# Kernel optimization log

Measured on AMD Instinct MI355X. Metric: run time of the kernel, lower is better.

Reference implementation:

```python
import math
import jax, jax.numpy as jnp
from jax import lax
import numpy as np

D_MODEL = 1024
BATCH = 16
SEQ = 2048
DEPTH = 4

ROPE_THETA = 10000.0
QBLOCK = 128
NORM_EPS = 1e-6
NEG_INF = -1e30

MLA_HEADS = 8
MLA_Q_LORA = 384
MLA_KV_LORA = 256
MLA_NOPE = 64
MLA_ROPE = 32
MLA_V = 64
SWA_HEADS = 8
SWA_KV_HEADS = 2
SWA_HD = 64
SWA_WINDOW = 128
DIFF_HEADS = 4
DIFF_HD = 64
FOX_HEADS = 8
FOX_HD = 64
FORGET_BIAS_MEAN = 3.0

EVEN_WIDTH = MLA_HEADS * MLA_V + SWA_HEADS * SWA_HD
ODD_WIDTH = DIFF_HEADS * 2 * DIFF_HD + FOX_HEADS * FOX_HD
EVEN_SPLITS = [MLA_Q_LORA, MLA_KV_LORA, MLA_ROPE, SWA_HEADS * SWA_HD,
               SWA_KV_HEADS * SWA_HD, SWA_KV_HEADS * SWA_HD, EVEN_WIDTH]
ODD_SPLITS = [DIFF_HEADS * 2 * DIFF_HD, DIFF_HEADS * 2 * DIFF_HD, DIFF_HEADS * 2 * DIFF_HD,
              FOX_HEADS * FOX_HD, FOX_HEADS * FOX_HD, FOX_HEADS * FOX_HD, FOX_HEADS, ODD_WIDTH]
EVEN_IN = sum(EVEN_SPLITS)
ODD_IN = sum(ODD_SPLITS)


def rmsnorm(x, g):
    xf = x.astype(jnp.float32)
    y = xf * lax.rsqrt(jnp.mean(xf * xf, axis=-1, keepdims=True) + NORM_EPS)
    return (y * g.astype(jnp.float32)).astype(x.dtype)


def split_cols(z, sizes):
    offs = [int(o) for o in np.cumsum(sizes)[:-1]]
    return jnp.split(z, offs, axis=-1)


def rope_tables(seq, dim):
    inv = 1.0 / (ROPE_THETA ** (jnp.arange(0, dim, 2, dtype=jnp.float32) / dim))
    ang = jnp.arange(seq, dtype=jnp.float32)[:, None] * inv[None, :]
    return jnp.cos(ang), jnp.sin(ang)


def apply_rope(x, cos, sin):
    half = x.shape[-1] // 2
    x1, x2 = x[..., :half], x[..., half:]
    c = cos[None, :, None, :].astype(x.dtype)
    s = sin[None, :, None, :].astype(x.dtype)
    return jnp.concatenate([x1 * c - x2 * s, x2 * c + x1 * s], axis=-1)


def causal_block_mask(blk, seq):
    t = blk * QBLOCK + jnp.arange(QBLOCK)
    return jnp.arange(seq)[None, :] <= t[:, None]


def sweep_query_blocks(block_fn, q_arrays):
    b, s = q_arrays[0].shape[0], q_arrays[0].shape[1]
    nblk = s // QBLOCK

    def to_blocks(a):
        return jnp.moveaxis(a.reshape(b, nblk, QBLOCK, *a.shape[2:]), 1, 0)

    xs = (jnp.arange(nblk), tuple(to_blocks(a) for a in q_arrays))
    out = lax.map(lambda args: block_fn(args[0], *args[1]), xs)
    out = jnp.moveaxis(out, 0, 1)
    return out.reshape(b, s, *out.shape[3:])


def mla_attention(q_nope, q_rope, k_nope, k_rope, v):
    seq = k_nope.shape[1]
    scale = (MLA_NOPE + MLA_ROPE) ** -0.5

    def block(blk, qn, qr):
        s = jnp.einsum('bqhd,bkhd->bhqk', qn, k_nope) + jnp.einsum('bqhr,bkr->bhqk', qr, k_rope)
        s = jnp.where(causal_block_mask(blk, seq), s.astype(jnp.float32) * scale, NEG_INF)
        p = jax.nn.softmax(s, axis=-1).astype(v.dtype)
        return jnp.einsum('bhqk,bkhd->bqhd', p, v)

    return sweep_query_blocks(block, (q_nope, q_rope))


def swa_sink_attention(q, k, v, sinks):
    b, s, h, d = q.shape
    kvh = k.shape[2]
    g = h // kvh
    w = SWA_WINDOW
    n = s // w
    qb = q.reshape(b, n, w, kvh, g, d)

    def band(a):
        ap = jnp.pad(a, ((0, 0), (w, 0), (0, 0), (0, 0))).reshape(b, n + 1, w, kvh, d)
        return jnp.concatenate([ap[:, :-1], ap[:, 1:]], axis=2)

    kb, vb = band(k), band(v)
    sc = jnp.einsum('bnqkgd,bnjkd->bnkgqj', qb, kb).astype(jnp.float32) * (d ** -0.5)
    qpos = (jnp.arange(n) * w)[:, None, None] + jnp.arange(w)[None, :, None]
    kpos = (jnp.arange(n) * w - w)[:, None, None] + jnp.arange(2 * w)[None, None, :]
    mask = (kpos <= qpos) & (qpos - kpos < w) & (kpos >= 0)
    sc = jnp.where(mask[None, :, None, None], sc, NEG_INF)
    sink = jnp.broadcast_to(sinks.astype(jnp.float32).reshape(1, 1, kvh, g, 1, 1), sc.shape[:-1] + (1,))
    p = jax.nn.softmax(jnp.concatenate([sc, sink], axis=-1), axis=-1)[..., :-1].astype(v.dtype)
    o = jnp.einsum('bnkgqj,bnjkd->bnqkgd', p, vb)
    return o.reshape(b, s, h, d)


def diff_attention(q1, q2, k1, k2, v, lam):
    seq = k1.shape[1]
    scale = DIFF_HD ** -0.5

    def block(blk, a, c):
        mask = causal_block_mask(blk, seq)
        s1 = jnp.where(mask, jnp.einsum('bqhd,bkhd->bhqk', a, k1).astype(jnp.float32) * scale, NEG_INF)
        s2 = jnp.where(mask, jnp.einsum('bqhd,bkhd->bhqk', c, k2).astype(jnp.float32) * scale, NEG_INF)
        p = (jax.nn.softmax(s1, axis=-1) - lam * jax.nn.softmax(s2, axis=-1)).astype(v.dtype)
        return jnp.einsum('bhqk,bkhe->bqhe', p, v)

    return sweep_query_blocks(block, (q1, q2))


def forgetting_attention(q, k, v, fcum):
    seq = k.shape[1]
    scale = FOX_HD ** -0.5
    f_key = jnp.transpose(fcum, (0, 2, 1))

    def block(blk, qb, fq):
        s = jnp.einsum('bqhd,bkhd->bhqk', qb, k).astype(jnp.float32) * scale
        s = s + jnp.transpose(fq, (0, 2, 1))[..., None] - f_key[:, :, None, :]
        s = jnp.where(causal_block_mask(blk, seq), s, NEG_INF)
        p = jax.nn.softmax(s, axis=-1).astype(v.dtype)
        return jnp.einsum('bhqk,bkhd->bqhd', p, v)

    return sweep_query_blocks(block, (q, fcum))


def even_mixer(h, w_in, q_norm, kv_norm, w_uq, w_ukv, sinks, w_out, rope_lat, rope_head):
    b, s, _ = h.shape
    z = h @ w_in
    z_cq, z_ckv, z_kr, z_sq, z_sk, z_sv, z_gate = split_cols(z, EVEN_SPLITS)
    cos_r, sin_r = rope_lat
    cos_h, sin_h = rope_head
    q = (rmsnorm(z_cq, q_norm) @ w_uq).reshape(b, s, MLA_HEADS, MLA_NOPE + MLA_ROPE)
    q_nope = q[..., :MLA_NOPE]
    q_rope = apply_rope(q[..., MLA_NOPE:], cos_r, sin_r)
    kv = (rmsnorm(z_ckv, kv_norm) @ w_ukv).reshape(b, s, MLA_HEADS, MLA_NOPE + MLA_V)
    k_nope = kv[..., :MLA_NOPE]
    v_mla = kv[..., MLA_NOPE:]
    k_rope = apply_rope(z_kr[:, :, None, :], cos_r, sin_r)[:, :, 0, :]
    o_mla = mla_attention(q_nope, q_rope, k_nope, k_rope, v_mla).reshape(b, s, MLA_HEADS * MLA_V)
    q_s = apply_rope(z_sq.reshape(b, s, SWA_HEADS, SWA_HD), cos_h, sin_h)
    k_s = apply_rope(z_sk.reshape(b, s, SWA_KV_HEADS, SWA_HD), cos_h, sin_h)
    v_s = z_sv.reshape(b, s, SWA_KV_HEADS, SWA_HD)
    o_swa = swa_sink_attention(q_s, k_s, v_s, sinks).reshape(b, s, SWA_HEADS * SWA_HD)
    o = jnp.concatenate([o_mla, o_swa], axis=-1) * jax.nn.silu(z_gate)
    return o @ w_out


def odd_mixer(h, w_in, forget_bias, lam_p, subln, w_out, rope_head, layer):
    b, s, _ = h.shape
    z = h @ w_in
    z_dq, z_dk, z_dv, z_fq, z_fk, z_fv, z_ff, z_gate = split_cols(z, ODD_SPLITS)
    cos_h, sin_h = rope_head
    q = apply_rope(z_dq.reshape(b, s, 2 * DIFF_HEADS, DIFF_HD), cos_h, sin_h).reshape(b, s, DIFF_HEADS, 2, DIFF_HD)
    k = apply_rope(z_dk.reshape(b, s, 2 * DIFF_HEADS, DIFF_HD), cos_h, sin_h).reshape(b, s, DIFF_HEADS, 2, DIFF_HD)
    v_d = z_dv.reshape(b, s, DIFF_HEADS, 2 * DIFF_HD)
    lam_init = 0.8 - 0.6 * math.exp(-0.3 * layer)
    lp = lam_p.astype(jnp.float32)
    lam = jnp.exp(jnp.sum(lp[0] * lp[1])) - jnp.exp(jnp.sum(lp[2] * lp[3])) + lam_init
    o_d = diff_attention(q[:, :, :, 0], q[:, :, :, 1], k[:, :, :, 0], k[:, :, :, 1], v_d, lam)
    o_d = (rmsnorm(o_d, subln) * (1.0 - lam_init)).reshape(b, s, DIFF_HEADS * 2 * DIFF_HD)
    fq = z_fq.reshape(b, s, FOX_HEADS, FOX_HD)
    fk = z_fk.reshape(b, s, FOX_HEADS, FOX_HD)
    fv = z_fv.reshape(b, s, FOX_HEADS, FOX_HD)
    logf = jax.nn.log_sigmoid(z_ff.astype(jnp.float32) + forget_bias.astype(jnp.float32))
    fcum = jnp.cumsum(logf, axis=1)
    o_f = forgetting_attention(fq, fk, fv, fcum).reshape(b, s, FOX_HEADS * FOX_HD)
    o = jnp.concatenate([o_d, o_f], axis=-1) * jax.nn.silu(z_gate)
    return o @ w_out


def setup_inputs(seed: int = 0) -> dict:
    key = jax.random.key(seed)
    ks = jax.random.split(key, 20)
    n_even = (DEPTH + 1) // 2
    n_odd = DEPTH // 2

    def nrm(k, shape, std):
        return std * jax.random.normal(k, shape, jnp.float32)

    return {
        'x': nrm(ks[0], (BATCH, SEQ, D_MODEL), 1.0),
        'c': nrm(ks[1], (BATCH, D_MODEL), 1.0),
        'w_ada': nrm(ks[2], (DEPTH, D_MODEL, 3 * D_MODEL), 0.5 * D_MODEL ** -0.5),
        'b_ada': nrm(ks[3], (DEPTH, 3 * D_MODEL), 0.01),
        'g_pre': 1.0 + nrm(ks[4], (DEPTH, D_MODEL), 0.02),
        'g_post': 1.0 + nrm(ks[5], (DEPTH, D_MODEL), 0.02),
        'ev_w_in': nrm(ks[6], (n_even, D_MODEL, EVEN_IN), D_MODEL ** -0.5),
        'ev_q_norm': 1.0 + nrm(ks[7], (n_even, MLA_Q_LORA), 0.02),
        'ev_kv_norm': 1.0 + nrm(ks[8], (n_even, MLA_KV_LORA), 0.02),
        'ev_w_uq': nrm(ks[9], (n_even, MLA_Q_LORA, MLA_HEADS * (MLA_NOPE + MLA_ROPE)), MLA_Q_LORA ** -0.5),
        'ev_w_ukv': nrm(ks[10], (n_even, MLA_KV_LORA, MLA_HEADS * (MLA_NOPE + MLA_V)), MLA_KV_LORA ** -0.5),
        'ev_sinks': nrm(ks[11], (n_even, SWA_HEADS), 0.5),
        'ev_w_out': nrm(ks[12], (n_even, EVEN_WIDTH, D_MODEL), EVEN_WIDTH ** -0.5),
        'od_w_in': nrm(ks[13], (n_odd, D_MODEL, ODD_IN), D_MODEL ** -0.5),
        'od_forget_bias': FORGET_BIAS_MEAN + nrm(ks[14], (n_odd, FOX_HEADS), 0.5),
        'od_lambda': nrm(ks[15], (n_odd, 4, DIFF_HD), 0.1),
        'od_subln': 1.0 + nrm(ks[16], (n_odd, 2 * DIFF_HD), 0.02),
        'od_w_out': nrm(ks[17], (n_odd, ODD_WIDTH, D_MODEL), ODD_WIDTH ** -0.5),
    }


def reference(x, c, w_ada, b_ada, g_pre, g_post, ev_w_in, ev_q_norm, ev_kv_norm, ev_w_uq, ev_w_ukv,
              ev_sinks, ev_w_out, od_w_in, od_forget_bias, od_lambda, od_subln, od_w_out):
    seq = x.shape[1]
    rope_head = rope_tables(seq, SWA_HD)
    rope_lat = rope_tables(seq, MLA_ROPE)
    cond = jax.nn.silu(c)
    for layer in range(DEPTH):
        mod = cond @ w_ada[layer] + b_ada[layer]
        shift, scale, gate = jnp.split(mod, 3, axis=-1)
        h = rmsnorm(x, g_pre[layer]) * (1.0 + scale[:, None, :]) + shift[:, None, :]
        i = layer // 2
        if layer % 2 == 0:
            y = even_mixer(h, ev_w_in[i], ev_q_norm[i], ev_kv_norm[i], ev_w_uq[i], ev_w_ukv[i],
                           ev_sinks[i], ev_w_out[i], rope_lat, rope_head)
        else:
            y = odd_mixer(h, od_w_in[i], od_forget_bias[i], od_lambda[i], od_subln[i], od_w_out[i],
                          rope_head, layer)
        x = x + gate[:, None, :] * rmsnorm(y, g_post[layer])
    return x
```

## Files before the change

### kernel.hip

```cpp
#include <hip/hip_runtime.h>
#include <hip/hip_cooperative_groups.h>
#include <cstdio>
#include <type_traits>
namespace cg = cooperative_groups;

#define DI __device__ __forceinline__
#define LAS __attribute__((address_space(3)))
typedef unsigned short bf16_t;
typedef short bf16x8 __attribute__((ext_vector_type(8)));
typedef short s16x4 __attribute__((ext_vector_type(4)));
typedef float f32x2 __attribute__((ext_vector_type(2)));
typedef float f32x4 __attribute__((ext_vector_type(4)));
typedef float f32x16 __attribute__((ext_vector_type(16)));
typedef unsigned u32x2 __attribute__((ext_vector_type(2)));
typedef unsigned u32x4 __attribute__((ext_vector_type(4)));
typedef __bf16 bf16x2_t __attribute__((ext_vector_type(2)));

constexpr int T = 32768, DM = 1024, NB = 16, SEQ = 2048;
constexpr float LOG2E = 1.4426950408889634f;
constexpr float EPS = 1e-6f;

constexpr size_t SZ_WEVIN = 2560ull * 1024 * 2, SZ_WODIN = 4096ull * 1024 * 2, SZ_WUQ = 768ull * 384 * 2, SZ_WUKV = 1024ull * 256 * 2, SZ_WOUT = 1024ull * 1024 * 2;
constexpr size_t WS_WEVIN = 0;
constexpr size_t WS_WODIN = WS_WEVIN + 2 * SZ_WEVIN;
constexpr size_t WS_WUQ = WS_WODIN + 2 * SZ_WODIN;
constexpr size_t WS_WUKV = WS_WUQ + 2 * SZ_WUQ;
constexpr size_t WS_WEVOUT = WS_WUKV + 2 * SZ_WUKV;
constexpr size_t WS_WODOUT = WS_WEVOUT + 2 * SZ_WOUT;
constexpr size_t WS_MOD = WS_WODOUT + 2 * SZ_WOUT;
constexpr size_t WS_COSH = WS_MOD + 4ull * 16 * 3072 * 4;
constexpr size_t WS_SINH = WS_COSH + 2048ull * 32 * 4;
constexpr size_t WS_COSR = WS_SINH + 2048ull * 32 * 4;
constexpr size_t WS_SINR = WS_COSR + 2048ull * 16 * 4;
constexpr size_t WS_LOGF = WS_SINR + 2048ull * 16 * 4;
constexpr size_t WS_FCUM = WS_LOGF + (size_t)T * 8 * 4;
constexpr size_t WS_HBUF = (WS_FCUM + (size_t)T * 8 * 4 + 4095) & ~(size_t)4095;
constexpr size_t WS_OBUF = WS_HBUF + (size_t)T * 1024 * 2;
constexpr size_t WS_ZBUF = WS_OBUF + (size_t)T * 1024 * 2;
constexpr size_t WS_QBUF = WS_ZBUF + (size_t)T * 2560 * 2;
constexpr size_t WS_BAR = WS_ZBUF + (size_t)T * 4096 * 2;
constexpr size_t WS_PART = WS_BAR + 256;
constexpr size_t WS_END = WS_PART + (size_t)T * 20 * 4;

struct Params {
  const float *x, *c, *w_ada, *b_ada, *g_pre, *g_post, *ev_w_in, *ev_q_norm, *ev_kv_norm, *ev_w_uq, *ev_w_ukv, *ev_sinks, *ev_w_out,
      *od_w_in, *od_forget_bias, *od_lambda, *od_subln, *od_w_out;
  float* out;
  unsigned char* ws;
};

DI int opaque_tid() { int t = threadIdx.x; asm volatile("" : "+v"(t)); return t; }
DI float bflo(unsigned u) { return __uint_as_float(u << 16); }
DI float bfhi(unsigned u) { return __uint_as_float(u & 0xffff0000u); }
DI unsigned pk2(float lo, float hi) { f32x2 f = {lo, hi}; bf16x2_t b = __builtin_convertvector(f, bf16x2_t); return __builtin_bit_cast(unsigned, b); }
DI bf16_t f2bf(float f) { return (bf16_t)(pk2(f, 0.f) & 0xffffu); }
DI float fast_exp2(float x) { return __builtin_amdgcn_exp2f(x); }
DI float silu_f(float x) { return x * __builtin_amdgcn_rcpf(1.f + fast_exp2(-x * LOG2E)); }
DI float wave_sum(float v) {
#pragma unroll
  for (int o = 32; o >= 1; o >>= 1) v += __shfl_xor(v, o);
  return v;
}

namespace pg8 {
constexpr int BM = 256, BK = 64, HALF = 128, HTB = HALF * BK * 2, STAGE_BYTES = 8 * HTB, NXCD = 8, WGM = 8;
DI int lds_byte(int r, int c) { const int st = (r >> 4) * 2 + (c >> 5), rr = r & 15, cc = c & 31, ob = rr * 64 + cc * 2; return st * 1024 + (ob ^ (((ob >> 9) & 1) << 5)); }
DI void stage_rc(int b, int& R, int& C) { const int st = b / 1024, sb = b % 1024, swz = sb ^ (((sb >> 9) & 1) << 5); R = (st >> 1) * 16 + swz / 64; C = (st & 1) * 32 + (swz % 64) / 2; }
DI int perm32(int rho) { const int n = rho >> 4, i = rho & 15; return 8 * (i >> 2) + 4 * n + (i & 3); }
struct Unit { int pm, pn; };
struct Gemm { const bf16_t* A; const bf16_t* Bt; int M, N, K, lda; };
struct StaticOrder {
  int nM, nN, nwg, G, c;
  DI void init(int M, int N, int G_, int c_) { nM = M / BM; nN = N / BM; nwg = nM * nN; G = G_; c = c_; }
  DI bool next(int i, Unit& u) const {
    const long L = (long)i * G + c; if (L >= nwg) return false;
    int wgid = (int)L; { const int q = nwg / NXCD, r = nwg % NXCD, xcd = wgid % NXCD, off = wgid / NXCD; wgid = (xcd < r ? xcd * (q + 1) : r * (q + 1) + (xcd - r) * q) + off; }
    const int nig = WGM * nN, gid = wgid / nig, fm = gid * WGM, gsz = (nM - fm) < WGM ? (nM - fm) : WGM;
    u.pm = fm + ((wgid % nig) % gsz); u.pn = (wgid % nig) / gsz; return true;
  }
};

template <class Epi>
DI void gemm_phase(LAS unsigned char* lds, const Gemm g, const StaticOrder& S, const Epi& E) {
  const int tid = opaque_tid(), wid = __builtin_amdgcn_readfirstlane(tid >> 6), lane = tid & 63, wr = wid >> 2, wc = wid & 3, fr = lane & 15, fq = lane >> 4;
  const int K = g.K, nt = K / BK, lda = g.lda;
  unsigned voffA[2], voffB[2];
#pragma unroll
  for (int i = 0; i < 2; ++i) { int R, C; stage_rc(tid * 16 + i * 8192, R, C); const int Rb = (R & ~31) + perm32(R & 31);
    voffA[i] = (unsigned)(R * lda + C) * 2u; voffB[i] = (unsigned)(Rb * K + C) * 2u; }
  const size_t kstep = (size_t)(BK * 2);
  const size_t hstepA = (size_t)HALF * lda * 2, hstepB = (size_t)HALF * K * 2;
  const size_t tstepA = 2 * hstepA, tstepB = 2 * hstepB;
  const unsigned ldsw = (unsigned)wid * 1024u;
  const int aoff = lds_byte(wr * 64 + fr, fq * 8), boff = lds_byte(wc * 32 + fr, fq * 8);
#define PG8_SA(b, h) (((b) * 2 + (h)) * HTB)
#define PG8_SB(b, h) ((4 + (b) * 2 + (h)) * HTB)
#define PG8_STAGE(bufoff, gbase, voff) do { _Pragma("unroll") for (int _i = 0; _i < 2; ++_i) \
    __builtin_amdgcn_global_load_lds((const unsigned*)((const char*)(gbase) + (voff)[_i]), (LAS unsigned*)(lds + (bufoff) + ldsw + _i * 8192), 16, 0, 0); } while (0)
#define PG8_LDA(dst, b, h) do { _Pragma("unroll") for (int m = 0; m < 4; ++m) _Pragma("unroll") for (int k = 0; k < 2; ++k) dst[m][k] = *(const LAS bf16x8*)(lds + PG8_SA(b, h) + aoff + m * 2048 + k * 1024); } while (0)
#define PG8_LDB(dst, b, h) do { _Pragma("unroll") for (int n = 0; n < 2; ++n) _Pragma("unroll") for (int k = 0; k < 2; ++k) dst[n][k] = *(const LAS bf16x8*)(lds + PG8_SB(b, h) + boff + n * 2048 + k * 1024); } while (0)
#define PG8_MMA(ai, bj, At, Bt) do { __builtin_amdgcn_s_setprio(1); _Pragma("unroll") for (int m = 0; m < 4; ++m) _Pragma("unroll") for (int n = 0; n < 2; ++n) _Pragma("unroll") for (int k = 0; k < 2; ++k) \
    acc[ai][bj][m][n] = __builtin_amdgcn_mfma_f32_16x16x32_bf16(Bt[n][k], At[m][k], acc[ai][bj][m][n], 0, 0, 0); __builtin_amdgcn_s_setprio(0); } while (0)
#define PG8_WAIT_V(n) asm volatile("s_waitcnt vmcnt(" #n ")" ::: "memory")
#define PG8_WAIT_L(n) asm volatile("s_waitcnt lgkmcnt(" #n ")" ::: "memory")
#define PG8_BAR __builtin_amdgcn_s_barrier()
#define PG8_SCHED __builtin_amdgcn_sched_barrier(0)
  Unit cur, nxt; int ui = 0;
  if (!S.next(0, cur)) return;
  f32x4 acc[2][2][4][2];
#pragma unroll
  for (int a = 0; a < 2; ++a)
#pragma unroll
    for (int b = 0; b < 2; ++b)
#pragma unroll
      for (int m = 0; m < 4; ++m)
#pragma unroll
        for (int n = 0; n < 2; ++n) acc[a][b][m][n] = (f32x4){0.f, 0.f, 0.f, 0.f};
  bf16x8 At[4][2], B0[2][2], B1[2][2];
  const char* cA = (const char*)g.A + (size_t)cur.pm * tstepA; const char* cB = (const char*)g.Bt + (size_t)cur.pn * tstepB;
  PG8_STAGE(PG8_SB(0, 0), cB, voffB); PG8_STAGE(PG8_SA(0, 0), cA, voffA); PG8_STAGE(PG8_SB(0, 1), cB + hstepB, voffB); PG8_STAGE(PG8_SA(0, 1), cA + hstepA, voffA);
  if (wr == 1) PG8_BAR;
  PG8_WAIT_V(4); PG8_BAR;
  PG8_STAGE(PG8_SB(1, 0), cB + kstep, voffB); PG8_STAGE(PG8_SA(1, 0), cA + kstep, voffA); PG8_STAGE(PG8_SB(1, 1), cB + hstepB + kstep, voffB);
  PG8_WAIT_V(6); PG8_BAR;
  for (;;) {
// ... 147 lines not shown
    const int k = tk * 64 + kk;
    float v = 0.f;
    if (sc >= 0) { v = W[(size_t)k * Nsrc + sc]; if (g) v *= g[k]; }
    tile[nl * 72 + kk] = f2bf(v);
  }
  __syncthreads();
  { const int n2 = tid >> 3, ch = tid & 7;
    const u32x4 v = *(const LAS u32x4*)(tile + n2 * 72 + ch * 8);
    *(u32x4*)(Wt + (size_t)(tn * 64 + n2) * K + tk * 64 + ch * 8) = v; }
  __syncthreads();
}

DI void prologue(const Params& p, LAS unsigned char* lds) {
  const int tid = opaque_tid(), G = gridDim.x, bid = blockIdx.x;
  unsigned char* ws = p.ws;
  for (int idx = bid * 512 + tid; idx < 2048 * 48; idx += G * 512) {
    const bool isH = idx < 2048 * 32;
    const int j = isH ? idx : idx - 2048 * 32;
    const int pos = isH ? (j >> 5) : (j >> 4), i = isH ? (j & 31) : (j & 15);
    const float e = isH ? (float)(2 * i) * (1.f / 64.f) : (float)(2 * i) * (1.f / 32.f);
    const float inv = fast_exp2(-e * 13.287712379549449f);
    const float ang = (float)pos * inv;
    double t = (double)ang * 0.15915494309189535; t -= rint(t);
    const float fr = (float)t;
    const float cv = __builtin_amdgcn_cosf(fr), sv = __builtin_amdgcn_sinf(fr);
    if (isH) { ((float*)(ws + WS_COSH))[j] = cv; ((float*)(ws + WS_SINH))[j] = sv; }
    else { ((float*)(ws + WS_COSR))[j] = cv; ((float*)(ws + WS_SINR))[j] = sv; }
  }
  constexpr int NT0 = 40 * 16, NT1 = 64 * 16, NT2 = 12 * 6, NT3 = 16 * 4, NT4 = 16 * 16;
  constexpr int PER_I = NT0 + NT1 + NT2 + NT3 + 2 * NT4;
  for (int job = bid; job < 2 * PER_I; job += G) {
    const int i = job / PER_I; int j = job - i * PER_I;
    if (j < NT0) { convert_tile(lds, p.ev_w_in + (size_t)i * 1024 * 2464, 2464, 1024, (bf16_t*)(ws + WS_WEVIN + i * SZ_WEVIN), 0, nullptr, j / 16, j % 16); continue; }
    j -= NT0;
    if (j < NT1) { convert_tile(lds, p.od_w_in + (size_t)i * 1024 * 4104, 4104, 1024, (bf16_t*)(ws + WS_WODIN + i * SZ_WODIN), 1, nullptr, j / 16, j % 16); continue; }
    j -= NT1;
    if (j < NT2) { convert_tile(lds, p.ev_w_uq + (size_t)i * 384 * 768, 768, 384, (bf16_t*)(ws + WS_WUQ + i * SZ_WUQ), 2, p.ev_q_norm + i * 384, j / 6, j % 6); continue; }
    j -= NT2;
    if (j < NT3) { convert_tile(lds, p.ev_w_ukv + (size_t)i * 256 * 1024, 1024, 256, (bf16_t*)(ws + WS_WUKV + i * SZ_WUKV), 3, p.ev_kv_norm + i * 256, j / 4, j % 4); continue; }
    j -= NT3;
    if (j < NT4) { convert_tile(lds, p.ev_w_out + (size_t)i * 1024 * 1024, 1024, 1024, (bf16_t*)(ws + WS_WEVOUT + i * SZ_WOUT), 4, nullptr, j / 16, j % 16); continue; }
    j -= NT4;
    convert_tile(lds, p.od_w_out + (size_t)i * 1024 * 1024, 1024, 1024, (bf16_t*)(ws + WS_WODOUT + i * SZ_WOUT), 4, nullptr, j / 16, j % 16);
  }
  const int item0 = G - 1 - bid;
  if (item0 < 192) {
    LAS float* cond = (LAS float*)lds;
    LAS float* red = (LAS float*)(lds + 65536);
    for (int e = tid; e < 16 * 1024; e += 512) { const int b = e >> 10, k = e & 1023; cond[k * 16 + b] = silu_f(p.c[e]); }
    __syncthreads();
    for (int item = item0; item < 192; item += G) {
      const int l = item / 48, n0 = (item % 48) * 64;
      const int col = tid & 63, kg = tid >> 6;
      float a[16];
#pragma unroll
      for (int b = 0; b < 16; ++b) a[b] = 0.f;
      const float* wp = p.w_ada + (size_t)l * 1024 * 3072 + n0 + col;
      for (int k = kg * 128; k < kg * 128 + 128; ++k) {
        const float w = wp[(size_t)k * 3072];
#pragma unroll
        for (int b4 = 0; b4 < 4; ++b4) { const f32x4 cv = *(const LAS f32x4*)(cond + k * 16 + b4 * 4);
          a[b4 * 4 + 0] += cv[0] * w; a[b4 * 4 + 1] += cv[1] * w; a[b4 * 4 + 2] += cv[2] * w; a[b4 * 4 + 3] += cv[3] * w; }
      }
#pragma unroll
      for (int b = 0; b < 16; ++b) red[(kg * 16 + b) * 64 + col] = a[b];
      __syncthreads();
      for (int e = tid; e < 1024; e += 512) { const int b = e >> 6, cc = e & 63; float s = 0.f;
#pragma unroll
        for (int k8 = 0; k8 < 8; ++k8) s += red[(k8 * 16 + b) * 64 + cc];
        ((float*)(ws + WS_MOD))[((size_t)l * 16 + b) * 3072 + n0 + cc] = s + p.b_ada[l * 3072 + n0 + cc]; }
      __syncthreads();
    }
  }
}

DI void rowwise_phase(const Params& p, LAS unsigned char* lds, int lp, int ln) {
  const int tid = opaque_tid(), lane = tid & 63, wid = tid >> 6;
  const int gw = blockIdx.x * 8 + wid, nw = gridDim.x * 8;
  unsigned char* ws = p.ws;
  const float* mod = (const float*)(ws + WS_MOD);
  const bf16_t* ybuf = (const bf16_t*)(ws + WS_HBUF);
  bf16_t* hbuf = (bf16_t*)(ws + WS_HBUF);
  const bool ff = (ln < 4) && (ln & 1);
  float fbias[8];
#pragma unroll
  for (int h = 0; h < 8; ++h) fbias[h] = 0.f;
  LAS f32x4* wl = (LAS f32x4*)lds;
  if (ff) {
    const float* w = p.od_w_in + (size_t)(ln >> 1) * 1024 * 4104 + 3072;
    for (int c = tid; c < 1024; c += 512) {
      const f32x4 w0 = *(const f32x4*)(w + (size_t)c * 4104), w1 = *(const f32x4*)(w + (size_t)c * 4104 + 4);
      const int ln_ = (c & 255) >> 2, e = c & 3, j = c >> 8;
      wl[(j * 4 + e) * 64 + ln_] = w0; wl[1024 + (j * 4 + e) * 64 + ln_] = w1;
    }
#pragma unroll
    for (int h = 0; h < 8; ++h) fbias[h] = p.od_forget_bias[(ln >> 1) * 8 + h];
    __syncthreads();
  }
  for (int row = gw; row < T; row += nw) {
    const int b = row >> 11;
    f32x4 xv[4];
    const float* xin = (lp <= 0 ? p.x : p.out) + (size_t)row * DM;
#pragma unroll
    for (int j = 0; j < 4; ++j) xv[j] = *(const f32x4*)(xin + 4 * lane + 256 * j);
    if (lp >= 0) {
      f32x4 yv[4]; float ss = 0.f;
#pragma unroll
      for (int j = 0; j < 4; ++j) { const u32x2 u = *(const u32x2*)(ybuf + (size_t)row * DM + 4 * lane + 256 * j);
        yv[j] = (f32x4){bflo(u.x), bfhi(u.x), bflo(u.y), bfhi(u.y)}; ss += yv[j][0] * yv[j][0] + yv[j][1] * yv[j][1] + yv[j][2] * yv[j][2] + yv[j][3] * yv[j][3]; }
      ss = wave_sum(ss);
      const float rs = rsqrtf(ss * (1.f / DM) + EPS);
#pragma unroll
      for (int j = 0; j < 4; ++j) {
        const int c = 4 * lane + 256 * j;
        const f32x4 gt = *(const f32x4*)(mod + ((size_t)lp * 16 + b) * 3072 + 2048 + c);
        const f32x4 gp = *(const f32x4*)(p.g_post + lp * DM + c);
        xv[j] = xv[j] + gt * (yv[j] * rs * gp);
        *(f32x4*)(p.out + (size_t)row * DM + c) = xv[j];
      }
    }
    if (ln < 4) {
      float ss = 0.f;
#pragma unroll
      for (int j = 0; j < 4; ++j) ss += xv[j][0] * xv[j][0] + xv[j][1] * xv[j][1] + xv[j][2] * xv[j][2] + xv[j][3] * xv[j][3];
      ss = wave_sum(ss);
      const float rs = rsqrtf(ss * (1.f / DM) + EPS);
      float zf[8];
#pragma unroll
      for (int h = 0; h < 8; ++h) zf[h] = 0.f;
#pragma unroll
      for (int j = 0; j < 4; ++j) {
        const int c = 4 * lane + 256 * j;
        const f32x4 sh = *(const f32x4*)(mod + ((size_t)ln * 16 + b) * 3072 + c);
        const f32x4 sc = *(const f32x4*)(mod + ((size_t)ln * 16 + b) * 3072 + 1024 + c);
        const f32x4 gp = *(const f32x4*)(p.g_pre + ln * DM + c);
        const f32x4 hv = (xv[j] * rs * gp) * (sc + 1.f) + sh;
        u32x2 w; w.x = pk2(hv[0], hv[1]); w.y = pk2(hv[2], hv[3]);
        *(u32x2*)(hbuf + (size_t)row * DM + c) = w;
        if (ff) {
#pragma unroll
          for (int e = 0; e < 4; ++e) {
            const f32x4 w0 = wl[(j * 4 + e) * 64 + lane], w1 = wl[1024 + (j * 4 + e) * 64 + lane];
            zf[0] += hv[e] * w0[0]; zf[1] += hv[e] * w0[1]; zf[2] += hv[e] * w0[2]; zf[3] += hv[e] * w0[3];
            zf[4] += hv[e] * w1[0]; zf[5] += hv[e] * w1[1]; zf[6] += hv[e] * w1[2]; zf[7] += hv[e] * w1[3];
          }
        }
      }
      if (ff) {
#pragma unroll
        for (int h = 0; h < 8; ++h) zf[h] = wave_sum(zf[h]);
        if (lane < 8) {
          float z = 0.f;
#pragma unroll
          for (int h = 0; h < 8; ++h) z = (lane == h) ? zf[h] + fbias[h] : z;
          const float ls = fminf(z, 0.f) - __builtin_amdgcn_logf(1.f + fast_exp2(-fabsf(z) * LOG2E)) * 0.6931471805599453f;
          ((float*)(ws + WS_LOGF))[(size_t)row * 8 + lane] = ls;
        }
      }
    }
  }
  __syncthreads();
}

DI void fox_scan(const Params& p, LAS unsigned char* lds, int bh) {
  const int tid = opaque_tid();
  const int b = bh >> 3, h = bh & 7;
  const float* logf_ = (const float*)(p.ws + WS_LOGF);
  float* fcum = (float*)(p.ws + WS_FCUM) + (size_t)bh * SEQ;
  LAS float* s = (LAS float*)lds;
  float v[4];
#pragma unroll
  for (int j = 0; j < 4; ++j) v[j] = logf_[((size_t)b * SEQ + 4 * tid + j) * 8 + h];
  v[1] += v[0]; v[2] += v[1]; v[3] += v[2];
  s[tid] = v[3];
  __syncthreads();
  for (int off = 1; off < 512; off <<= 1) {
    float t = 0.f;
    if (tid >= off) t = s[tid - off];
    __syncthreads();
    s[tid] += t;
    __syncthreads();
  }
  const float excl = s[tid] - v[3];
#pragma unroll
  for (int j = 0; j < 4; ++j) fcum[4 * tid + j] = -8.0f * (excl + v[j]);
  __syncthreads();
}

struct AttnArgs { const bf16_t *q, *k, *k2, *v, *gate; bf16_t* out; const float* fcum; int ldq, ldk, ldk2, ldv, ldo, ldg; float sl2, sink; };

DI float half_max(float x) {
  const unsigned u = __float_as_uint(x);
  auto r = __builtin_amdgcn_permlane32_swap(u, u, false, false);
  return fmaxf(__uint_as_float(r[0]), __uint_as_float(r[1]));
}
DI float half_sum(float x) {
  const unsigned u = __float_as_uint(x);
  auto r = __builtin_amdgcn_permlane32_swap(u, u, false, false);
  return __uint_as_float(r[0]) + __uint_as_float(r[1]);
}

template <int N> DI void wait_vmcnt() { asm volatile("s_waitcnt vmcnt(%0)" ::"n"(N) : "memory"); }
DI void raw_barrier() { asm volatile("" ::: "memory"); __builtin_amdgcn_s_barrier(); asm volatile("" ::: "memory"); }

template <int DQK, int DV, int MODE>
DI void attn_item(LAS unsigned char* lds, const AttnArgs& a, int qb) {
  constexpr int KSTR = DQK * 2 + 16, VSTR = (DV == 64) ? 192 : 320;
  constexpr int KG16 = KSTR / 16, VG16 = VSTR / 16;
  constexpr int KCH = KG16, VCH = VG16, NCH = KCH + VCH;
  constexpr int TILE = NCH * 1024 + (MODE == 2 ? 2048 : 0);
  constexpr int NSLOT = (NCH + 7) / 8, REM = NCH - 8 * (NSLOT - 1);
  constexpr int FX = (MODE == 2) ? 1 : 0;
  constexpr int NKS = DQK / 16, NBLK = DV / 32;
  static_assert(5 * TILE <= 155648, "ring too large");
  const int tid = opaque_tid(), wid = __builtin_amdgcn_readfirstlane(tid >> 6), lane = tid & 63, r = lane & 31, hh = lane >> 5;
  const int q0 = qb * 256, qw = q0 + 32 * wid, myq = qw + r;
  const float c = a.sl2, tau = 8.0f / a.sl2;
  bf16x8 qf[NKS];
#pragma unroll
  for (int ks = 0; ks < NKS; ++ks) qf[ks] = *(const bf16x8*)(a.q + (size_t)myq * a.ldq + 16 * ks + 8 * hh);
  int lo = 0; const int hi = 4 * (qb + 1);
  if (MODE == 1) { lo = 4 * qb - 2; if (lo < 0) lo = 0; }
  const int last_w = (qw + 31) >> 6;
  int first_w = 0;
  if (MODE == 1) { first_w = (qw > 127 ? qw - 127 : 0) >> 6; }
  const char* sp[NSLOT]; unsigned sst[NSLOT];
#pragma unroll
  for (int j = 0; j < NSLOT; ++j) {
    const int ch_ = 8 * j + wid;
    if (ch_ < KCH) {
      const int p = ch_ * 64 + lane, row = p / KG16, g = p - row * KG16;
      if (DQK == 96 && g >= 8 && g < 12) { sp[j] = (const char*)(a.k2 + (size_t)row * a.ldk2 + 8 * (g - 8)); sst[j] = (unsigned)(128 * a.ldk2); }
      else { sp[j] = (const char*)(a.k + (size_t)row * a.ldk + 8 * (g < 8 ? g : 0)); sst[j] = (unsigned)(128 * a.ldk); }
    } else {
      const int p = (ch_ - KCH) * 64 + lane, row = (p / VG16) & 63, g = p - (p / VG16) * VG16;
      sp[j] = (const char*)(a.v + (size_t)row * a.ldv + 8 * (g < DV / 8 ? g : 0)); sst[j] = (unsigned)(128 * a.ldv);
    }
  }
  auto issue = [&](int kt) {
// ... 247 lines not shown
      LAS unsigned char* Vl = Kl + KCH * 1024 + (4 * hh + q4) * VSTR + (16 * grp) * 2 + 8 * p4;
#pragma unroll
      for (int st = 0; st < 4; ++st)
#pragma unroll
        for (int bl = 0; bl < NBLK; ++bl) {
          LAS unsigned char* ad = Vl + (16 * st) * VSTR + (32 * bl) * 2;
          const s16x4 lo_ = __builtin_amdgcn_ds_read_tr16_b64_v4i16((LAS s16x4*)ad);
          const s16x4 hi_ = __builtin_amdgcn_ds_read_tr16_b64_v4i16((LAS s16x4*)(ad + 8 * VSTR));
          const bf16x8 vf = __builtin_shufflevector(lo_, hi_, 0, 1, 2, 3, 4, 5, 6, 7);
          O[bl] = __builtin_amdgcn_mfma_f32_32x32x16_bf16(vf, pf[st >> 1][st & 1], O[bl], 0, 0, 0);
        }
    }
    const float l = half_sum(l0 + l1);
    const float inv = 1.f / l;
#pragma unroll
    for (int bl = 0; bl < NBLK; ++bl)
#pragma unroll
      for (int g = 0; g < 4; ++g) {
        const int f = h4 * 64 + 32 * bl + 8 * g + 4 * hh;
        float o0 = O[bl][4 * g + 0] * inv, o1 = O[bl][4 * g + 1] * inv, o2 = O[bl][4 * g + 2] * inv, o3 = O[bl][4 * g + 3] * inv;
        const u32x2 gv = *(const u32x2*)(a.gate + (size_t)myq * a.ldg + f);
        o0 *= silu_f(bflo(gv.x)); o1 *= silu_f(bfhi(gv.x)); o2 *= silu_f(bflo(gv.y)); o3 *= silu_f(bfhi(gv.y));
        u32x2 w; w.x = pk2(o0, o1); w.y = pk2(o2, o3);
        *(u32x2*)(a.out + (size_t)myq * a.ldo + f) = w;
      }
  }
  __syncthreads();
}

DI bool team_item(int G, int c, int n, int& bh, int& qb) {
  if (G == 256) {
    const int x = c & 7, li = c >> 3, t = li >> 3, i = li & 7;
    bh = x + 8 * (4 * t + n);
    const int j = (i + 4) & 7;
    qb = (n == 0) ? i : (n == 1) ? 7 - i : (n == 2) ? j : 7 - j;
    return true;
  }
  const int idx = n * G + ((n & 1) ? (G - 1 - c) : c);
  if (idx >= 1024) return false;
  qb = 7 - idx / 128; bh = idx % 128;
  return true;
}

DI int snake_idx(int round, int G, int c) { return round * G + ((round & 1) ? (G - 1 - c) : c); }

DI void attn_even(const Params& p, LAS unsigned char* lds, int i) {
  const int G = gridDim.x, c = blockIdx.x;
  unsigned char* ws = p.ws;
  const bf16_t* z = (const bf16_t*)(ws + WS_ZBUF);
  const bf16_t* qb_ = (const bf16_t*)(ws + WS_QBUF);
  const bf16_t* kv = (const bf16_t*)(ws + WS_HBUF);
  bf16_t* ob = (bf16_t*)(ws + WS_OBUF);
  for (int rd = 0; rd * G < 1024; ++rd) {
    int qb, bh;
    if (!team_item(G, c, rd, bh, qb)) continue;
    const int b = bh >> 3, hd = bh & 7;
    AttnArgs a;
    a.q = qb_ + (size_t)b * SEQ * 768 + hd * 96; a.ldq = 768;
    a.k = kv + (size_t)b * SEQ * 1024 + hd * 128; a.ldk = 1024;
    a.k2 = z + (size_t)b * SEQ * 2560 + 2432; a.ldk2 = 2560;
    a.v = kv + (size_t)b * SEQ * 1024 + hd * 128 + 64; a.ldv = 1024;
    a.out = ob + (size_t)b * SEQ * 1024 + hd * 64; a.ldo = 1024;
    a.gate = z + (size_t)b * SEQ * 2560 + 768 + hd * 64; a.ldg = 2560;
    a.fcum = nullptr; a.sl2 = 0.10206207261596577f * LOG2E; a.sink = 0.f;
    attn_item<96, 64, 0>(lds, a, qb);
  }
  for (int it = c; it < 256; it += G) {
    const int b = it >> 4, kvh = (it >> 3) & 1, qb = it & 7;
    AttnArgs a;
    const bf16_t* zb = z + (size_t)b * SEQ * 2560;
    a.q = zb + kvh * 256; a.ldq = 2560;
    a.k = zb + 512 + kvh * 64; a.ldk = 2560; a.k2 = nullptr; a.ldk2 = 0;
    a.v = zb + 640 + kvh * 64; a.ldv = 2560;
    a.out = ob + (size_t)b * SEQ * 1024 + 512 + kvh * 256; a.ldo = 1024;
    a.gate = zb + 768 + 512 + kvh * 256; a.ldg = 2560;
    a.fcum = nullptr; a.sl2 = 0.125f * LOG2E; a.sink = 0.f;
    float sk[4];
#pragma unroll
    for (int h4 = 0; h4 < 4; ++h4) sk[h4] = p.ev_sinks[i * 8 + kvh * 4 + h4] * LOG2E;
    swa_item(lds, a, sk, qb);
  }
}

DI void attn_odd(const Params& p, LAS unsigned char* lds) {
  const int G = gridDim.x, c = blockIdx.x;
  unsigned char* ws = p.ws;
  const bf16_t* z = (const bf16_t*)(ws + WS_ZBUF);
  bf16_t* od = (bf16_t*)(ws + WS_HBUF);
  bf16_t* ob = (bf16_t*)(ws + WS_OBUF);
  for (int rd = 0; rd * G < 1024; ++rd) {
    int qb, bh;
    if (!team_item(G, c, rd, bh, qb)) continue;
    const int b = bh >> 3, j = bh & 7;
    AttnArgs a;
    const bf16_t* zb = z + (size_t)b * SEQ * 4096;
    a.q = zb + j * 64; a.ldq = 4096;
    a.k = zb + 512 + j * 64; a.ldk = 4096; a.k2 = nullptr; a.ldk2 = 0;
    a.v = zb + 1024 + (j >> 1) * 128; a.ldv = 4096;
    a.out = od + (size_t)b * SEQ * 1024 + j * 128; a.ldo = 1024;
    a.gate = nullptr; a.ldg = 0;
    a.fcum = nullptr; a.sl2 = 0.125f * LOG2E; a.sink = 0.f;
#ifndef SKIP_DIFF
    attn_item<64, 128, 0>(lds, a, qb);
#endif
  }
  for (int rd = 0; rd * G < 1024; ++rd) {
    int qb, bh;
    if (!team_item(G, c, rd, bh, qb)) continue;
    const int b = bh >> 3, hd = bh & 7;
    AttnArgs a;
    const bf16_t* zb = z + (size_t)b * SEQ * 4096;
    a.q = zb + 1536 + hd * 64; a.ldq = 4096;
    a.k = zb + 2048 + hd * 64; a.ldk = 4096; a.k2 = nullptr; a.ldk2 = 0;
    a.v = zb + 2560 + hd * 64; a.ldv = 4096;
    a.out = ob + (size_t)b * SEQ * 1024 + 512 + hd * 64; a.ldo = 1024;
    a.gate = zb + 3072 + 512 + hd * 64; a.ldg = 4096;
    a.fcum = (const float*)(ws + WS_FCUM) + (size_t)bh * SEQ; a.sl2 = 0.125f * LOG2E; a.sink = 0.f;
#ifndef SKIP_FOX
    attn_item<64, 64, 2>(lds, a, qb);
#endif
  }
}

DI void diff_combine(const Params& p, int layer) {
  const int tid = opaque_tid(), lane = tid & 63, wid = tid >> 6;
  const int gw = blockIdx.x * 8 + wid, nw = gridDim.x * 8;
  const int i = layer >> 1;
  unsigned char* ws = p.ws;
  const bf16_t* od = (const bf16_t*)(ws + WS_HBUF);
  const bf16_t* z = (const bf16_t*)(ws + WS_ZBUF);
  bf16_t* ob = (bf16_t*)(ws + WS_OBUF);
  const float* lp = p.od_lambda + i * 256;
  const float s1 = wave_sum(lp[lane] * lp[64 + lane]), s2 = wave_sum(lp[128 + lane] * lp[192 + lane]);
  const float lam_init = 0.8f - 0.6f * expf(-0.3f * (float)layer);
  const float lam = expf(s1) - expf(s2) + lam_init;
  const int hd = lane >> 4, dv = (lane & 15) * 8;
  float sub[8];
#pragma unroll
  for (int e = 0; e < 8; ++e) sub[e] = p.od_subln[i * 128 + dv + e] * (1.f - lam_init);
  for (int row = gw; row < T; row += nw) {
    const u32x4 a = *(const u32x4*)(od + (size_t)row * 1024 + (2 * hd) * 128 + dv);
    const u32x4 b = *(const u32x4*)(od + (size_t)row * 1024 + (2 * hd + 1) * 128 + dv);
    const u32x4 g = *(const u32x4*)(z + (size_t)row * 4096 + 3072 + hd * 128 + dv);
    float d[8]; float ss = 0.f;
#pragma unroll
    for (int e = 0; e < 4; ++e) { d[2 * e] = bflo(a[e]) - lam * bflo(b[e]); d[2 * e + 1] = bfhi(a[e]) - lam * bfhi(b[e]); ss += d[2 * e] * d[2 * e] + d[2 * e + 1] * d[2 * e + 1]; }
    ss += __shfl_xor(ss, 1); ss += __shfl_xor(ss, 2); ss += __shfl_xor(ss, 4); ss += __shfl_xor(ss, 8);
    const float rs = rsqrtf(ss * (1.f / 128.f) + EPS);
    u32x4 w;
#pragma unroll
    for (int e = 0; e < 4; ++e) {
      const float o0 = d[2 * e] * rs * sub[2 * e] * silu_f(bflo(g[e])), o1 = d[2 * e + 1] * rs * sub[2 * e + 1] * silu_f(bfhi(g[e]));
      w[e] = pk2(o0, o1);
    }
    *(u32x4*)(ob + (size_t)row * 1024 + hd * 128 + dv) = w;
  }
}


DI void grid_barrier(unsigned* ctr, unsigned& epoch) {
  asm volatile("s_waitcnt vmcnt(0)" ::: "memory");
  __syncthreads();
  epoch += 1;
  if (threadIdx.x == 0) {
    __builtin_amdgcn_fence(__ATOMIC_RELEASE, "agent");
    asm volatile("s_waitcnt vmcnt(0)" ::: "memory");
    __hip_atomic_fetch_add(ctr, 1u, __ATOMIC_RELAXED, __HIP_MEMORY_SCOPE_AGENT);
    const unsigned target = epoch * gridDim.x;
    while (__hip_atomic_load(ctr, __ATOMIC_RELAXED, __HIP_MEMORY_SCOPE_AGENT) < target) __builtin_amdgcn_s_sleep(1);
    __builtin_amdgcn_fence(__ATOMIC_ACQUIRE, "agent");
    asm volatile("s_waitcnt vmcnt(0)" ::: "memory");
  }
  __syncthreads();
}

__global__ void __launch_bounds__(512) fwd_megakernel(Params p) {
  extern __shared__ __attribute__((aligned(16))) unsigned char lds_raw[];
  LAS unsigned char* lds = (LAS unsigned char*)lds_raw;
  cg::grid_group grid = cg::this_grid();
  unsigned char* ws = p.ws;
  const int G = gridDim.x, bid = blockIdx.x;
  const float* cosH = (const float*)(ws + WS_COSH); const float* sinH = (const float*)(ws + WS_SINH);
  const float* cosR = (const float*)(ws + WS_COSR); const float* sinR = (const float*)(ws + WS_SINR);

  unsigned* bar_ctr = (unsigned*)(ws + WS_BAR); unsigned bar_epoch = 0;
  if (bid == 0 && threadIdx.x == 0) __hip_atomic_store(bar_ctr, 0u, __ATOMIC_RELAXED, __HIP_MEMORY_SCOPE_AGENT);
#ifndef SKIP_PRO
  prologue(p, lds);
#endif
  grid.sync();
#pragma unroll
  for (int layer = 0; layer < 4; ++layer) {
    const int i = layer >> 1; const bool odd = layer & 1;
#ifndef SKIP_ROW
    rowwise_phase(p, lds, layer - 1, layer);
#endif
    grid_barrier(bar_ctr, bar_epoch);
    {
#ifndef SKIP_SCAN
      if (odd && bid < 128) fox_scan(p, lds, bid);
#endif
      pg8::Gemm g; g.A = (const bf16_t*)(ws + WS_HBUF); g.lda = 1024; g.K = 1024; g.M = T;
      Epi e; e.out = (bf16_t*)(ws + WS_ZBUF); e.pin = nullptr; e.pslot = 0; e.nK = 0; e.qmode = 0; e.pout = odd ? nullptr : (float*)(ws + WS_PART); e.cosH = cosH; e.sinH = sinH; e.cosR = cosR; e.sinR = sinR;
      if (!odd) { g.Bt = (const bf16_t*)(ws + WS_WEVIN + i * SZ_WEVIN); g.N = 2560; e.ldc = 2560; e.rope64_end = 640; e.rope32_lo = 2432; e.rope32_hi = 2464; }
      else { g.Bt = (const bf16_t*)(ws + WS_WODIN + i * SZ_WODIN); g.N = 4096; e.ldc = 4096; e.rope64_end = 1024; e.rope32_lo = 0; e.rope32_hi = 0; }
      pg8::StaticOrder S; S.init(g.M, g.N, G, bid);
#ifndef SKIP_G1
      pg8::gemm_phase<Epi>(lds, g, S, e);
#endif
    }
    grid_barrier(bar_ctr, bar_epoch);
    if (!odd) {
      for (int which = 0; which < 2; ++which) {
        pg8::Gemm g; g.M = T; g.lda = 2560;
        Epi e; e.rope64_end = 0; e.rope32_lo = 0; e.rope32_hi = 0; e.cosH = cosH; e.sinH = sinH; e.cosR = cosR; e.sinR = sinR; e.pout = nullptr; e.pin = (const float*)(ws + WS_PART);
        if (which == 0) { g.A = (const bf16_t*)(ws + WS_ZBUF) + 1792; g.Bt = (const bf16_t*)(ws + WS_WUQ + i * SZ_WUQ); g.N = 768; g.K = 384;
          e.out = (bf16_t*)(ws + WS_QBUF); e.ldc = 768; e.qmode = 1; e.pslot = 0; e.nK = 384; }
        else { g.A = (const bf16_t*)(ws + WS_ZBUF) + 2176; g.Bt = (const bf16_t*)(ws + WS_WUKV + i * SZ_WUKV); g.N = 1024; g.K = 256;
          e.out = (bf16_t*)(ws + WS_HBUF); e.ldc = 1024; e.qmode = 0; e.pslot = 12; e.nK = 256; }
        pg8::StaticOrder S; S.init(g.M, g.N, G, bid);
#ifndef SKIP_G2
        pg8::gemm_phase<Epi>(lds, g, S, e);
#endif
      }
      grid_barrier(bar_ctr, bar_epoch);
#ifndef SKIP_ATTE
      attn_even(p, lds, i);
#endif
      grid_barrier(bar_ctr, bar_epoch);
    } else {
#ifndef SKIP_ATTO
      attn_odd(p, lds);
#endif
      grid_barrier(bar_ctr, bar_epoch);
#ifndef SKIP_COMB
      diff_combine(p, layer);
#endif
      grid_barrier(bar_ctr, bar_epoch);
    }
    {
      pg8::Gemm g; g.A = (const bf16_t*)(ws + WS_OBUF); g.lda = 1024; g.K = 1024; g.M = T; g.N = 1024;
      g.Bt = (const bf16_t*)(ws + (odd ? WS_WODOUT : WS_WEVOUT) + i * SZ_WOUT);
      Epi e; e.out = (bf16_t*)(ws + WS_HBUF); e.ldc = 1024; e.pin = nullptr; e.pslot = 0; e.pout = nullptr; e.nK = 0; e.qmode = 0; e.rope64_end = 0; e.rope32_lo = 0; e.rope32_hi = 0;
      e.cosH = cosH; e.sinH = sinH; e.cosR = cosR; e.sinR = sinR;
      pg8::StaticOrder S; S.init(g.M, g.N, G, bid);
#ifndef SKIP_G3
      pg8::gemm_phase<Epi>(lds, g, S, e);
#endif
    }
    grid_barrier(bar_ctr, bar_epoch);
  }
#ifndef SKIP_ROW
  rowwise_phase(p, lds, 3, 4);
#endif
}

constexpr int LDS_BYTES = 155648;

extern "C" void kernel_launch(void* const* d_in, const int* in_sizes, int n_in, void* d_out, int out_size, void* d_ws, size_t ws_size, hipStream_t stream) {
  static int grid_blocks = 0;
  if (grid_blocks == 0) {
    int dev = 0, cus = 0, per_cu = 0;
    if (hipGetDevice(&dev) != hipSuccess || hipDeviceGetAttribute(&cus, hipDeviceAttributeMultiprocessorCount, dev) != hipSuccess) { fprintf(stderr, "device query failed\n"); grid_blocks = -1; return; }
    if (hipFuncSetAttribute((const void*)fwd_megakernel, hipFuncAttributeMaxDynamicSharedMemorySize, LDS_BYTES) != hipSuccess) { fprintf(stderr, "hipFuncSetAttribute failed\n"); grid_blocks = -1; return; }
    if (hipOccupancyMaxActiveBlocksPerMultiprocessor(&per_cu, (const void*)fwd_megakernel, 512, LDS_BYTES) != hipSuccess || per_cu < 1) { fprintf(stderr, "occupancy query: %d\n", per_cu); per_cu = 1; }
    (void)hipGetLastError();
    grid_blocks = cus;
    if (ws_size < WS_END) { fprintf(stderr, "workspace too small: %zu < %zu\n", ws_size, (size_t)WS_END); grid_blocks = -1; return; }
  }
  if (grid_blocks < 0) return;
  Params p{};
  const float** fp = (const float**)&p;
  for (int i = 0; i < 18; ++i) fp[i] = (const float*)d_in[i];
  p.out = (float*)d_out; p.ws = (unsigned char*)d_ws;
  void* args[] = {&p};
  hipError_t e = hipLaunchCooperativeKernel((const void*)fwd_megakernel, dim3(grid_blocks), dim3(512), args, LDS_BYTES, stream);
  if (e != hipSuccess) fprintf(stderr, "cooperative launch failed: %s (grid %d)\n", hipGetErrorString(e), grid_blocks);
}
```

Measured before the change: 3.318 ms.

## Fuse differential-attention combine into attention phase and keep residual in bf16

```diff
diff --git a/kernel.hip b/kernel.hip
--- a/kernel.hip
+++ b/kernel.hip
@@ -40,7 +40,8 @@
 constexpr size_t WS_QBUF = WS_ZBUF + (size_t)T * 2560 * 2;
 constexpr size_t WS_BAR = WS_ZBUF + (size_t)T * 4096 * 2;
 constexpr size_t WS_PART = WS_BAR + 256;
-constexpr size_t WS_END = WS_PART + (size_t)T * 20 * 4;
+constexpr size_t WS_XBF = (WS_PART + (size_t)T * 20 * 4 + 4095) & ~(size_t)4095;
+constexpr size_t WS_END = WS_XBF + (size_t)T * 1024 * 2;
 
 struct Params {
   const float *x, *c, *w_ada, *b_ada, *g_pre, *g_post, *ev_w_in, *ev_q_norm, *ev_kv_norm, *ev_w_uq, *ev_w_ukv, *ev_sinks, *ev_w_out,
@@ -354,9 +355,6 @@
   const bf16_t* ybuf = (const bf16_t*)(ws + WS_HBUF);
   bf16_t* hbuf = (bf16_t*)(ws + WS_HBUF);
   const bool ff = (ln < 4) && (ln & 1);
-  float fbias[8];
-#pragma unroll
-  for (int h = 0; h < 8; ++h) fbias[h] = 0.f;
   LAS f32x4* wl = (LAS f32x4*)lds;
   if (ff) {
     const float* w = p.od_w_in + (size_t)(ln >> 1) * 1024 * 4104 + 3072;
@@ -365,16 +363,20 @@
       const int ln_ = (c & 255) >> 2, e = c & 3, j = c >> 8;
       wl[(j * 4 + e) * 64 + ln_] = w0; wl[1024 + (j * 4 + e) * 64 + ln_] = w1;
     }
-#pragma unroll
-    for (int h = 0; h < 8; ++h) fbias[h] = p.od_forget_bias[(ln >> 1) * 8 + h];
     __syncthreads();
   }
   for (int row = gw; row < T; row += nw) {
     const int b = row >> 11;
     f32x4 xv[4];
-    const float* xin = (lp <= 0 ? p.x : p.out) + (size_t)row * DM;
-#pragma unroll
-    for (int j = 0; j < 4; ++j) xv[j] = *(const f32x4*)(xin + 4 * lane + 256 * j);
+    bf16_t* xbf = (bf16_t*)(ws + WS_XBF) + (size_t)row * DM;
+    if (lp <= 0) {
+      const float* xin = p.x + (size_t)row * DM;
+#pragma unroll
+      for (int j = 0; j < 4; ++j) xv[j] = *(const f32x4*)(xin + 4 * lane + 256 * j);
+    } else {
+#pragma unroll
+      for (int j = 0; j < 4; ++j) { const u32x2 u = *(const u32x2*)(xbf + 4 * lane + 256 * j); xv[j] = (f32x4){bflo(u.x), bfhi(u.x), bflo(u.y), bfhi(u.y)}; }
+    }
     if (lp >= 0) {
       f32x4 yv[4]; float ss = 0.f;
 #pragma unroll
@@ -388,7 +390,8 @@
         const f32x4 gt = *(const f32x4*)(mod + ((size_t)lp * 16 + b) * 3072 + 2048 + c);
         const f32x4 gp = *(const f32x4*)(p.g_post + lp * DM + c);
         xv[j] = xv[j] + gt * (yv[j] * rs * gp);
-        *(f32x4*)(p.out + (size_t)row * DM + c) = xv[j];
+        if (ln >= 4) *(f32x4*)(p.out + (size_t)row * DM + c) = xv[j];
+        else { u32x2 w; w.x = pk2(xv[j][0], xv[j][1]); w.y = pk2(xv[j][2], xv[j][3]); *(u32x2*)(xbf + c) = w; }
       }
     }
     if (ln < 4) {
@@ -419,14 +422,19 @@
         }
       }
       if (ff) {
-#pragma unroll
-        for (int h = 0; h < 8; ++h) zf[h] = wave_sum(zf[h]);
-        if (lane < 8) {
-          float z = 0.f;
-#pragma unroll
-          for (int h = 0; h < 8; ++h) z = (lane == h) ? zf[h] + fbias[h] : z;
+        const bool b5 = lane & 32, b4 = lane & 16, b3 = lane & 8;
+        float w4[4], u2[2], t;
+#pragma unroll
+        for (int k = 0; k < 4; ++k) { const float send = b5 ? zf[k] : zf[4 + k], keep = b5 ? zf[4 + k] : zf[k]; w4[k] = keep + __shfl_xor(send, 32); }
+#pragma unroll
+        for (int k = 0; k < 2; ++k) { const float send = b4 ? w4[k] : w4[2 + k], keep = b4 ? w4[2 + k] : w4[k]; u2[k] = keep + __shfl_xor(send, 16); }
+        { const float send = b3 ? u2[0] : u2[1], keep = b3 ? u2[1] : u2[0]; t = keep + __shfl_xor(send, 8); }
+        t += __shfl_xor(t, 4); t += __shfl_xor(t, 2); t += __shfl_xor(t, 1);
+        if ((lane & 7) == 0) {
+          const int h = lane >> 3;
+          const float z = t + p.od_forget_bias[(ln >> 1) * 8 + h];
           const float ls = fminf(z, 0.f) - __builtin_amdgcn_logf(1.f + fast_exp2(-fabsf(z) * LOG2E)) * 0.6931471805599453f;
-          ((float*)(ws + WS_LOGF))[(size_t)row * 8 + lane] = ls;
+          ((float*)(ws + WS_LOGF))[(size_t)row * 8 + h] = ls;
         }
       }
     }
@@ -840,27 +848,64 @@
   }
 }
 
-DI void attn_odd(const Params& p, LAS unsigned char* lds) {
+DI void attn_odd(const Params& p, LAS unsigned char* lds, int layer) {
   const int G = gridDim.x, c = blockIdx.x;
   unsigned char* ws = p.ws;
   const bf16_t* z = (const bf16_t*)(ws + WS_ZBUF);
   bf16_t* od = (bf16_t*)(ws + WS_HBUF);
   bf16_t* ob = (bf16_t*)(ws + WS_OBUF);
-  for (int rd = 0; rd * G < 1024; ++rd) {
-    int qb, bh;
-    if (!team_item(G, c, rd, bh, qb)) continue;
-    const int b = bh >> 3, j = bh & 7;
-    AttnArgs a;
-    const bf16_t* zb = z + (size_t)b * SEQ * 4096;
-    a.q = zb + j * 64; a.ldq = 4096;
-    a.k = zb + 512 + j * 64; a.ldk = 4096; a.k2 = nullptr; a.ldk2 = 0;
-    a.v = zb + 1024 + (j >> 1) * 128; a.ldv = 4096;
-    a.out = od + (size_t)b * SEQ * 1024 + j * 128; a.ldo = 1024;
-    a.gate = nullptr; a.ldg = 0;
-    a.fcum = nullptr; a.sl2 = 0.125f * LOG2E; a.sink = 0.f;
+  {
+    for (int rd = 0; rd * G < 512; ++rd) {
+      int qb, bh2;
+      if (G == 256) { const int x = c & 7, li = c >> 3, t = li >> 3, i = li & 7; bh2 = x + 8 * (2 * t + rd); qb = (rd == 0) ? i : 7 - i; }
+      else { const int idx = snake_idx(rd, G, c); if (idx >= 512) continue; qb = 7 - idx / 64; bh2 = idx % 64; }
+      const int b = bh2 >> 2, h = bh2 & 3;
+      const bf16_t* zb = z + (size_t)b * SEQ * 4096;
+      for (int mp = 0; mp < 2; ++mp) {
+        const int j = 2 * h + mp;
+        AttnArgs a;
+        a.q = zb + j * 64; a.ldq = 4096;
+        a.k = zb + 512 + j * 64; a.ldk = 4096; a.k2 = nullptr; a.ldk2 = 0;
+        a.v = zb + 1024 + h * 128; a.ldv = 4096;
+        a.out = od + (size_t)b * SEQ * 1024 + j * 128; a.ldo = 1024;
+        a.gate = nullptr; a.ldg = 0;
+        a.fcum = nullptr; a.sl2 = 0.125f * LOG2E; a.sink = 0.f;
 #ifndef SKIP_DIFF
-    attn_item<64, 128, 0>(lds, a, qb);
+        attn_item<64, 128, 0>(lds, a, qb);
 #endif
+      }
+      __builtin_amdgcn_fence(__ATOMIC_SEQ_CST, "workgroup");
+      asm volatile("s_waitcnt vmcnt(0)" ::: "memory");
+      const int tid2 = opaque_tid(), lane = tid2 & 63, wid = tid2 >> 6, li_ = layer >> 1;
+      const float* lp = p.od_lambda + li_ * 256;
+      const float s1 = wave_sum(lp[lane] * lp[64 + lane]), s2 = wave_sum(lp[128 + lane] * lp[192 + lane]);
+      const float lam_init = 0.8f - 0.6f * fast_exp2(-0.3f * LOG2E * (float)layer);
+      const float lam = fast_exp2(s1 * LOG2E) - fast_exp2(s2 * LOG2E) + lam_init;
+      const int rsub = lane >> 4, dv = (lane & 15) * 8;
+      float sub[8];
+#pragma unroll
+      for (int e = 0; e < 8; ++e) sub[e] = p.od_subln[li_ * 128 + dv + e] * (1.f - lam_init);
+      const size_t row0 = (size_t)b * SEQ + qb * 256 + 32 * wid;
+#pragma unroll 2
+      for (int rr = 0; rr < 8; ++rr) {
+        const size_t row = row0 + 4 * rr + rsub;
+        const u32x4 va = *(const u32x4*)(od + row * 1024 + (2 * h) * 128 + dv);
+        const u32x4 vb = *(const u32x4*)(od + row * 1024 + (2 * h + 1) * 128 + dv);
+        const u32x4 vg = *(const u32x4*)(z + row * 4096 + 3072 + h * 128 + dv);
+        float d[8]; float ss = 0.f;
+#pragma unroll
+        for (int e = 0; e < 4; ++e) { d[2 * e] = bflo(va[e]) - lam * bflo(vb[e]); d[2 * e + 1] = bfhi(va[e]) - lam * bfhi(vb[e]); ss += d[2 * e] * d[2 * e] + d[2 * e + 1] * d[2 * e + 1]; }
+        ss += __shfl_xor(ss, 1); ss += __shfl_xor(ss, 2); ss += __shfl_xor(ss, 4); ss += __shfl_xor(ss, 8);
+        const float rs = rsqrtf(ss * (1.f / 128.f) + EPS);
+        u32x4 w;
+#pragma unroll
+        for (int e = 0; e < 4; ++e) {
+          const float o0 = d[2 * e] * rs * sub[2 * e] * silu_f(bflo(vg[e])), o1 = d[2 * e + 1] * rs * sub[2 * e + 1] * silu_f(bfhi(vg[e]));
+          w[e] = pk2(o0, o1);
+        }
+        *(u32x4*)(ob + row * 1024 + h * 128 + dv) = w;
+      }
+    }
   }
   for (int rd = 0; rd * G < 1024; ++rd) {
     int qb, bh;
@@ -988,11 +1033,7 @@
       grid_barrier(bar_ctr, bar_epoch);
     } else {
 #ifndef SKIP_ATTO
-      attn_odd(p, lds);
-#endif
-      grid_barrier(bar_ctr, bar_epoch);
-#ifndef SKIP_COMB
-      diff_combine(p, layer);
+      attn_odd(p, lds, layer);
 #endif
       grid_barrier(bar_ctr, bar_epoch);
     }
```

After: 3.220 ms. -3.0%, faster.
